# Kernel tuning notes

Hardware: AMD Instinct MI355X
Metric: run time of the kernel (lower is better)

Reference implementation:

```python
import math
import jax, jax.numpy as jnp
from jax import lax

D_MODEL = 1024
BATCH = 4
SEQ = 8192
DEPTH = 2

PLE_DIM = 256
MIX_WIDTH = D_MODEL
HEAD_DIM = 64
LRU_WIDTH = D_MODEL // 4
LRU_HEADS = LRU_WIDTH // HEAD_DIM
LRU_BLOCK = LRU_WIDTH // LRU_HEADS
LRU_C = 8.0
CONV_K = 4
ATT_WIDTH = D_MODEL // 4
ATT_HEADS = ATT_WIDTH // HEAD_DIM
ATT_BLOCK = 128
SSD_WIDTH = D_MODEL // 2
SSD_HEADS = SSD_WIDTH // HEAD_DIM
SSD_GROUPS = 2
SSD_HEADS_PER_GROUP = SSD_HEADS // SSD_GROUPS
SSD_STATE = 128
SSD_CHUNK = 128
SSD_CONV_DIM = SSD_WIDTH + 2 * SSD_GROUPS * SSD_STATE
FFN_DIM = 128 * ((8 * D_MODEL // 3 + 127) // 128)
ALPHA = (2.0 * DEPTH) ** 0.25
BETA = (8.0 * DEPTH) ** -0.25
LN_EPS = 1e-5
RMS_EPS = 1e-5
IN_SIZES = (LRU_WIDTH, LRU_WIDTH,
            ATT_WIDTH, ATT_WIDTH, ATT_WIDTH,
            ATT_HEADS,
            SSD_WIDTH, SSD_CONV_DIM, SSD_HEADS)
IN_WIDTH = sum(IN_SIZES)


def _split_points(sizes):
    pts, acc = [], 0
    for s in sizes[:-1]:
        acc += s
        pts.append(acc)
    return pts


def layer_norm(x, g, b):
    xf = x.astype(jnp.float32)
    mu = jnp.mean(xf, axis=-1, keepdims=True)
    var = jnp.mean(jnp.square(xf - mu), axis=-1, keepdims=True)
    y = (xf - mu) * lax.rsqrt(var + LN_EPS) * g.astype(jnp.float32) + b.astype(jnp.float32)
    return y.astype(x.dtype)


def swiglu(x, wg, wu, wd):
    return (jax.nn.silu(x @ wg) * (x @ wu)) @ wd


def causal_dwconv(u, w, b):
    c = u.shape[-1]
    y = lax.conv_general_dilated(u, w[:, None, :].astype(u.dtype), window_strides=(1,),
                                 padding=[(CONV_K - 1, 0)],
                                 dimension_numbers=("NWC", "WIO", "NWC"),
                                 feature_group_count=c)
    return y + b


def _lin_combine(e1, e2):
    a1, b1 = e1
    a2, b2 = e2
    return a1 * a2, a2 * b1 + b2


def rglru_block(u_raw, gate_raw, conv_w, conv_b, wa, ba, wx, bx, lam):
    bsz, s, _ = u_raw.shape
    u = causal_dwconv(u_raw, conv_w, conv_b)
    ub = u.reshape(bsz, s, LRU_HEADS, LRU_BLOCK)
    r = jax.nn.sigmoid(jnp.einsum("bshi,hij->bshj", ub, wa).reshape(bsz, s, LRU_WIDTH) + ba)
    ig = jax.nn.sigmoid(jnp.einsum("bshi,hij->bshj", ub, wx).reshape(bsz, s, LRU_WIDTH) + bx)
    log_a = -LRU_C * r.astype(jnp.float32) * jax.nn.softplus(-lam.astype(jnp.float32))
    a = jnp.exp(log_a)
    b = jnp.sqrt(-jnp.expm1(2.0 * log_a)) * (ig * u).astype(jnp.float32)
    _, h = lax.associative_scan(_lin_combine, (a, b), axis=1)
    return (h * jax.nn.gelu(gate_raw.astype(jnp.float32))).astype(u_raw.dtype)


def forgetting_attention(q, k, v, f_logit, b_f):
    bsz, s, _ = q.shape
    nblk = s // ATT_BLOCK
    log_f = jax.nn.log_sigmoid((f_logit + b_f).astype(jnp.float32))
    F = jnp.cumsum(log_f, axis=1).transpose(0, 2, 1)
    qh = q.astype(jnp.float32).reshape(bsz, s, ATT_HEADS, HEAD_DIM).transpose(0, 2, 1, 3) * (HEAD_DIM ** -0.5)
    kh = k.astype(jnp.float32).reshape(bsz, s, ATT_HEADS, HEAD_DIM).transpose(0, 2, 1, 3)
    vh = v.astype(jnp.float32).reshape(bsz, s, ATT_HEADS, HEAD_DIM).transpose(0, 2, 1, 3)
    q_blocks = qh.reshape(bsz, ATT_HEADS, nblk, ATT_BLOCK, HEAD_DIM).transpose(2, 0, 1, 3, 4)
    f_blocks = F.reshape(bsz, ATT_HEADS, nblk, ATT_BLOCK).transpose(2, 0, 1, 3)
    key_pos = jnp.arange(s)

    def one_block(args):
        qb, fb, bi = args
        logits = jnp.einsum("bhqd,bhkd->bhqk", qb, kh) + fb[..., :, None] - F[:, :, None, :]
        q_pos = bi * ATT_BLOCK + jnp.arange(ATT_BLOCK)
        logits = jnp.where(key_pos[None, :] <= q_pos[:, None], logits, -jnp.inf)
        w = jax.nn.softmax(logits, axis=-1)
        return jnp.einsum("bhqk,bhkd->bhqd", w, vh)

    out = lax.map(one_block, (q_blocks, f_blocks, jnp.arange(nblk)))
    out = out.transpose(1, 0, 3, 2, 4).reshape(bsz, s, ATT_WIDTH)
    return out.astype(q.dtype)


def segsum(x):
    t = x.shape[-1]
    xc = jnp.cumsum(x, axis=-1)
    seg = xc[..., :, None] - xc[..., None, :]
    mask = jnp.tril(jnp.ones((t, t), dtype=bool))
    return jnp.where(mask, seg, -jnp.inf)


def ssd_chunked(xs, a, bm, cm):
    bsz, s, h, p = xs.shape
    n = bm.shape[-1]
    c = s // SSD_CHUNK
    xs = xs.reshape(bsz, c, SSD_CHUNK, h, p)
    bm = bm.reshape(bsz, c, SSD_CHUNK, h, n)
    cm = cm.reshape(bsz, c, SSD_CHUNK, h, n)
    a = a.reshape(bsz, c, SSD_CHUNK, h).transpose(0, 3, 1, 2)
    a_cum = jnp.cumsum(a, axis=-1)
    L = jnp.exp(segsum(a))
    y_diag = jnp.einsum("bclhn,bcshn,bhcls,bcshp->bclhp", cm, bm, L, xs)
    decay_states = jnp.exp(a_cum[..., -1:] - a_cum)
    states = jnp.einsum("bclhn,bhcl,bclhp->bchpn", bm, decay_states, xs)
    states = jnp.concatenate([jnp.zeros_like(states[:, :1]), states], axis=1)
    decay_chunk = jnp.exp(segsum(jnp.pad(a_cum[..., -1], ((0, 0), (0, 0), (1, 0)))))
    states = jnp.einsum("bhzc,bchpn->bzhpn", decay_chunk, states)[:, :-1]
    y_off = jnp.einsum("bclhn,bchpn,bhcl->bclhp", cm, states, jnp.exp(a_cum))
    return (y_diag + y_off).reshape(bsz, s, h, p)


def ssd_mixer(z, xbc_raw, dt_raw, conv_w, conv_b, dt_bias, a_log, d_skip, norm_g):
    bsz, s, _ = z.shape
    xbc = jax.nn.silu(causal_dwconv(xbc_raw, conv_w, conv_b)).astype(jnp.float32)
    xs, bm, cm = jnp.split(xbc, [SSD_WIDTH, SSD_WIDTH + SSD_GROUPS * SSD_STATE], axis=-1)
    dt = jax.nn.softplus((dt_raw + dt_bias).astype(jnp.float32))
    A = -jnp.exp(a_log.astype(jnp.float32))
    xs_h = xs.reshape(bsz, s, SSD_HEADS, HEAD_DIM)
    bm_h = jnp.repeat(bm.reshape(bsz, s, SSD_GROUPS, SSD_STATE), SSD_HEADS_PER_GROUP, axis=2)
    cm_h = jnp.repeat(cm.reshape(bsz, s, SSD_GROUPS, SSD_STATE), SSD_HEADS_PER_GROUP, axis=2)
    y = ssd_chunked(xs_h * dt[..., None], A * dt, bm_h, cm_h)
    y = y + d_skip.astype(jnp.float32)[:, None] * xs_h
    y = y.reshape(bsz, s, SSD_WIDTH) * jax.nn.silu(z.astype(jnp.float32))
    yg = y.reshape(bsz, s, SSD_GROUPS, SSD_WIDTH // SSD_GROUPS)
    yg = yg * lax.rsqrt(jnp.mean(jnp.square(yg), axis=-1, keepdims=True) + RMS_EPS)
    y = yg.reshape(bsz, s, SSD_WIDTH) * norm_g.astype(jnp.float32)
    return y.astype(z.dtype)


def setup_inputs(seed: int = 0) -> dict:
    key = jax.random.key(seed)
    ks = iter(jax.random.split(key, 33))
    f32 = jnp.float32

    def nrm(shape, scale):
        return scale * jax.random.normal(next(ks), shape, f32)

    def gain(shape):
        return 1.0 + nrm(shape, 0.02)

    d = DEPTH
    out = {}
    out["x"] = nrm((BATCH, SEQ, D_MODEL), 1.0)
    out["p"] = nrm((DEPTH, BATCH, SEQ, PLE_DIM), 1.0)
    out["ln1_g"] = gain((d, D_MODEL))
    out["ln1_b"] = nrm((d, D_MODEL), 0.02)
    out["ffn1_wg"] = nrm((d, D_MODEL, FFN_DIM), BETA * D_MODEL ** -0.5)
    out["ffn1_wu"] = nrm((d, D_MODEL, FFN_DIM), BETA * D_MODEL ** -0.5)
    out["ffn1_wd"] = nrm((d, FFN_DIM, D_MODEL), BETA * FFN_DIM ** -0.5)
    out["w_in"] = nrm((d, D_MODEL, IN_WIDTH), D_MODEL ** -0.5)
    out["lru_conv_w"] = nrm((d, CONV_K, LRU_WIDTH), CONV_K ** -0.5)
    out["lru_conv_b"] = nrm((d, LRU_WIDTH), 0.02)
    out["lru_wa"] = nrm((d, LRU_HEADS, LRU_BLOCK, LRU_BLOCK), LRU_BLOCK ** -0.5)
    out["lru_ba"] = nrm((d, LRU_WIDTH), 0.02)
    out["lru_wx"] = nrm((d, LRU_HEADS, LRU_BLOCK, LRU_BLOCK), LRU_BLOCK ** -0.5)
    out["lru_bx"] = nrm((d, LRU_WIDTH), 0.02)
    a_c = jax.random.uniform(next(ks), (d, LRU_WIDTH), f32, 0.9, 0.999)
    a0 = a_c ** (1.0 / LRU_C)
    out["lru_lambda"] = jnp.log(a0) - jnp.log1p(-a0)
    out["fox_bf"] = 3.0 + nrm((d, ATT_HEADS), 0.1)
    out["ssd_conv_w"] = nrm((d, CONV_K, SSD_CONV_DIM), CONV_K ** -0.5)
    out["ssd_conv_b"] = nrm((d, SSD_CONV_DIM), 0.02)
    dt0 = jnp.exp(jax.random.uniform(next(ks), (d, SSD_HEADS), f32, math.log(1e-3), math.log(1e-1)))
    out["ssd_dt_bias"] = dt0 + jnp.log(-jnp.expm1(-dt0))
    out["ssd_a_log"] = jnp.log(jax.random.uniform(next(ks), (d, SSD_HEADS), f32, 1.0, 16.0))
    out["ssd_d"] = gain((d, SSD_HEADS))
    out["ssd_norm_g"] = gain((d, SSD_WIDTH))
    out["w_out"] = nrm((d, MIX_WIDTH, D_MODEL), BETA * MIX_WIDTH ** -0.5)
    out["ln2_g"] = gain((d, D_MODEL))
    out["ln2_b"] = nrm((d, D_MODEL), 0.02)
    out["ffn2_wg"] = nrm((d, D_MODEL, FFN_DIM), BETA * D_MODEL ** -0.5)
    out["ffn2_wu"] = nrm((d, D_MODEL, FFN_DIM), BETA * D_MODEL ** -0.5)
    out["ffn2_wd"] = nrm((d, FFN_DIM, D_MODEL), BETA * FFN_DIM ** -0.5)
    out["ln3_g"] = gain((d, D_MODEL))
    out["ln3_b"] = nrm((d, D_MODEL), 0.02)
    out["pe_proj"] = nrm((d, PLE_DIM, D_MODEL), BETA * PLE_DIM ** -0.5)
    out["pe_gate_w"] = nrm((d, D_MODEL, D_MODEL), D_MODEL ** -0.5)
    out["pe_gate_b"] = nrm((d, D_MODEL), 0.02)
    return out


def reference(x, p, ln1_g, ln1_b, ffn1_wg, ffn1_wu, ffn1_wd, w_in,
              lru_conv_w, lru_conv_b, lru_wa, lru_ba, lru_wx, lru_bx, lru_lambda,
              fox_bf, ssd_conv_w, ssd_conv_b, ssd_dt_bias, ssd_a_log, ssd_d, ssd_norm_g,
              w_out, ln2_g, ln2_b, ffn2_wg, ffn2_wu, ffn2_wd, ln3_g, ln3_b,
              pe_proj, pe_gate_w, pe_gate_b):
    pts = _split_points(IN_SIZES)
    for i in range(DEPTH):
        x = layer_norm(ALPHA * x + 0.5 * swiglu(x, ffn1_wg[i], ffn1_wu[i], ffn1_wd[i]), ln1_g[i], ln1_b[i])
        h = x @ w_in[i]
        u_lru, g_lru, q, k, v, f_logit, z, xbc, dt_raw = jnp.split(h, pts, axis=-1)
        y_a = rglru_block(u_lru, g_lru, lru_conv_w[i], lru_conv_b[i], lru_wa[i], lru_ba[i],
                          lru_wx[i], lru_bx[i], lru_lambda[i])
        y_b = forgetting_attention(q, k, v, f_logit, fox_bf[i])
        y_c = ssd_mixer(z, xbc, dt_raw, ssd_conv_w[i], ssd_conv_b[i], ssd_dt_bias[i],
                        ssd_a_log[i], ssd_d[i], ssd_norm_g[i])
        mix = jnp.concatenate([y_a, y_b, y_c], axis=-1) @ w_out[i]
        x = layer_norm(ALPHA * x + mix, ln2_g[i], ln2_b[i])
        x = layer_norm(ALPHA * x + 0.5 * swiglu(x, ffn2_wg[i], ffn2_wu[i], ffn2_wd[i]), ln3_g[i], ln3_b[i])
        x = x + jax.nn.sigmoid(x @ pe_gate_w[i] + pe_gate_b[i]) * (p[i] @ pe_proj[i])
    return x
```

## Files before the change

kernel.hip:

```cpp
#include <hip/hip_runtime.h>
#include <hip/hip_cooperative_groups.h>
#include <cstdio>
#include <cstdint>
namespace cg = cooperative_groups;
typedef unsigned short bf16;
constexpr int M = 32768, SEQ = 8192, D = 1024, FF = 2816, NIN = 3072, HBW = 2816, NTH = 512;
constexpr int HB_U = 0, HB_G = 256, HB_Q = 512, HB_K = 768, HB_V = 1024, HB_Z = 1280, HB_X = 1792;
constexpr float ALPHA = 1.4142135623730951f, LN_EPS = 1e-5f, RMS_EPS = 1e-5f, LOG2E = 1.4426950408889634f;
constexpr size_t MiB = 1u << 20;
constexpr size_t WS_W0 = 1 * MiB, WS_WL = 44 * MiB;
constexpr size_t OFF_UP1 = 0, OFF_DN1 = 11 * MiB, OFF_WIN = 16 * MiB + MiB / 2, OFF_WOUT = 22 * MiB + MiB / 2, OFF_UP2 = 24 * MiB + MiB / 2, OFF_DN2 = 35 * MiB + MiB / 2,
                 OFF_GATE = 41 * MiB, OFF_PROJ = 43 * MiB, OFF_LRUW = 43 * MiB + MiB / 2;
constexpr size_t WS_XBA = 89 * MiB, WS_XBB = 153 * MiB, WS_H = 217 * MiB, WS_SMALL = 393 * MiB, WS_YCAT = 395 * MiB, WS_MISC = 459 * MiB, WS_PB = 460 * MiB, WS_END = 492 * MiB;
constexpr size_t WS_STATE = WS_XBA;
constexpr size_t MISC_AGG = 0, MISC_CARRY = 512 * 1024, MISC_ATOT = 768 * 1024;
constexpr int LDS_BYTES = 147456;

struct KP { const float* in[33]; float* out; unsigned char* ws; };
__device__ __forceinline__ const float* kp_in(const KP& P, int i) { asm volatile("" : "+s"(i)); return P.in[i]; }
#define PIN(P, i) kp_in((P), (i))
__device__ __forceinline__ unsigned char* kp_ws(const KP& P) { int i = 0; asm volatile("" : "+s"(i)); return *(unsigned char* const*)((const char*)&P.ws + i); }
__device__ __forceinline__ float* kp_out(const KP& P) { int i = 0; asm volatile("" : "+s"(i)); return *(float* const*)((const char*)&P.out + i); }

__device__ __forceinline__ int lane_id_asm() { int l; asm volatile("v_mbcnt_lo_u32_b32 %0, -1, 0\n\tv_mbcnt_hi_u32_b32 %0, -1, %0" : "=v"(l)); return l; }
// ... 288 lines not shown
        asm volatile("s_waitcnt vmcnt(0)" ::: "memory");
        __hip_atomic_fetch_add(ctr, 1u, __ATOMIC_RELAXED, __HIP_MEMORY_SCOPE_AGENT);
        while (__hip_atomic_load(ctr, __ATOMIC_RELAXED, __HIP_MEMORY_SCOPE_AGENT) < target) __builtin_amdgcn_s_sleep(2);
        __builtin_amdgcn_fence(__ATOMIC_ACQUIRE, "agent");
        asm volatile("s_waitcnt vmcnt(0)" ::: "memory");
    }
    __syncthreads();
}
DI float shx(float v, int mask, int lane) { return __builtin_bit_cast(float, __builtin_amdgcn_ds_bpermute((lane ^ mask) << 2, __builtin_bit_cast(int, v))); }
DI float shup(float v, int o, int lane) { return __builtin_bit_cast(float, __builtin_amdgcn_ds_bpermute(((lane - o) & 63) << 2, __builtin_bit_cast(int, v))); }
DI float wave_sum(float v, int lane) {
#pragma unroll
    for (int o = 1; o < 64; o <<= 1) v += shx(v, o, lane);
    return v;
}
DI float softplusf(float v) { return fmaxf(v, 0.f) + log1pf(__expf(-fabsf(v))); }
DI float sigmoidf_(float v) { return 1.0f / (1.0f + __expf(-v)); }
DI int crow(int r, int hi) { return (r & 3) + 8 * (r >> 2) + 4 * hi; }
DI bf16x8 pack8(float a0, float a1, float a2, float a3, float a4, float a5, float a6, float a7) {
    u32x4 w; w.x = pk2(a0, a1); w.y = pk2(a2, a3); w.z = pk2(a4, a5); w.w = pk2(a6, a7); return __builtin_bit_cast(bf16x8, w);
}

DI void transpose_item(const float* W, int K, int N, bf16* WT, int mode, LAS float* scr, int item, int lane) {
    const int nblk = N / 32, kb = item / nblk, nb = item % nblk, k0 = 64 * kb, n0 = 32 * nb;
#pragma unroll 8
    for (int i = 0; i < 32; ++i) { const int kk = 2 * i + (lane >> 5); scr[kk * 33 + (lane & 31)] = W[(size_t)(k0 + kk) * N + n0 + (lane & 31)]; }
    asm volatile("s_waitcnt lgkmcnt(0)" ::: "memory");
    const int c = lane & 7;
    const int rbase = (mode == 0) ? n0 : (256 * (n0 >> 7) + (n0 & 127) + (mode == 2 ? 128 : 0));
#pragma unroll
// ... 76 lines not shown
    {
        const bf16* qp = hb + (rowbase + q0 + qi) * HBW + HB_Q + 64 * h + 8 * hi;
#pragma unroll
        for (int d0 = 0; d0 < 4; ++d0) { const u32x4 w = *(const u32x4*)(qp + 16 * d0);
            qf[d0] = pack8(bflo(w.x) * C2, bfhi(w.x) * C2, bflo(w.y) * C2, bfhi(w.y) * C2, bflo(w.z) * C2, bfhi(w.z) * C2, bflo(w.w) * C2, bfhi(w.w) * C2); }
    }
    const float fq2 = Fs[q0 + qi];
    float mrun = -1e30f, lrun = 0.f;
    f32x16 ot0, ot1;
#pragma unroll
    for (int r = 0; r < 16; ++r) { ot0[r] = 0.f; ot1[r] = 0.f; }
    const int ntiles = 4 * (qb + 1);
    const int krow = tid >> 3, kch = tid & 7, vrow = tid & 63, vch = tid >> 6;
    const bf16* kg = hb + (rowbase + krow) * HBW + HB_K + 64 * h + 8 * kch;
    const bf16* vg = hb + (rowbase + vrow) * HBW + HB_V + 64 * h + 8 * vch;
    u32x4 kreg = *(const u32x4*)kg, vreg = *(const u32x4*)vg;
    const int a = lane & 31, pa = (a & 0x13) | ((a & 4) << 1) | ((a & 8) >> 1);
    __syncthreads();
#define AT_STORE(buf) do { LAS unsigned char* Kb_ = lds + AT_KV + (buf) * AT_TILE; LAS unsigned char* Vb_ = lds + AT_KV + 2 * AT_TILE + (buf) * AT_TILE; \
        *(LAS u32x4*)(Kb_ + krow * 144 + 16 * kch) = kreg; \
        LAS unsigned short* vp_ = (LAS unsigned short*)(Vb_ + (8 * vch) * 144 + 2 * vrow); \
        vp_[0 * 72] = (unsigned short)(vreg.x & 0xffffu); vp_[1 * 72] = (unsigned short)(vreg.x >> 16); vp_[2 * 72] = (unsigned short)(vreg.y & 0xffffu); vp_[3 * 72] = (unsigned short)(vreg.y >> 16); \
        vp_[4 * 72] = (unsigned short)(vreg.z & 0xffffu); vp_[5 * 72] = (unsigned short)(vreg.z >> 16); vp_[6 * 72] = (unsigned short)(vreg.w & 0xffffu); vp_[7 * 72] = (unsigned short)(vreg.w >> 16); } while (0)
    AT_STORE(0);
    __syncthreads();
    for (int jt = 0; jt < ntiles; ++jt) {
        const int buf = jt & 1;
        if (jt + 1 < ntiles) { kreg = *(const u32x4*)(kg + (size_t)(jt + 1) * 64 * HBW); vreg = *(const u32x4*)(vg + (size_t)(jt + 1) * 64 * HBW); }
        if (64 * jt <= q0 + 31) {
            LAS const unsigned char* Kb = lds + AT_KV + buf * AT_TILE; LAS const unsigned char* Vb = lds + AT_KV + 2 * AT_TILE + buf * AT_TILE;
            f32x16 sp[2];
#pragma unroll
            for (int p = 0; p < 2; ++p) {
                LAS const float* fk = Fs + 64 * jt + 32 * p + 8 * hi;
                const f32x4 f0 = *(LAS const f32x4*)fk, f1 = *(LAS const f32x4*)(fk + 4), f2 = *(LAS const f32x4*)(fk + 16), f3 = *(LAS const f32x4*)(fk + 20);
#pragma unroll
                for (int j = 0; j < 4; ++j) { sp[p][j] = fq2 - f0[j]; sp[p][4 + j] = fq2 - f1[j]; sp[p][8 + j] = fq2 - f2[j]; sp[p][12 + j] = fq2 - f3[j]; }
#pragma unroll
                for (int d0 = 0; d0 < 4; ++d0) {
                    const bf16x8 kf = *(LAS const bf16x8*)(Kb + (32 * p + pa) * 144 + (16 * d0 + 8 * hi) * 2);
                    sp[p] = MFMA32(kf, qf[d0], sp[p]);
                }
            }
            if (64 * jt + 63 > q0) {
                const int qabs = q0 + qi;
#pragma unroll
                for (int p = 0; p < 2; ++p)
#pragma unroll
                    for (int r = 0; r < 16; ++r) { const int kv = 64 * jt + 32 * p + 16 * (r >> 3) + 8 * hi + (r & 7); if (kv > qabs) sp[p][r] = -1e30f; }
            }
            float mx = sp[0][0];
#pragma unroll
            for (int r = 1; r < 16; ++r) mx = fmaxf(mx, sp[0][r]);
#pragma unroll
            for (int r = 0; r < 16; ++r) mx = fmaxf(mx, sp[1][r]);
            mx = fmaxf(mx, shx(mx, 32, lane));
            const float mn = fmaxf(mrun, mx), alpha = __builtin_amdgcn_exp2f(mrun - mn);
            mrun = mn;
            float ls = 0.f;
#pragma unroll
            for (int p = 0; p < 2; ++p)
#pragma unroll
                for (int r = 0; r < 16; ++r) { const float e = __builtin_amdgcn_exp2f(sp[p][r] - mn); sp[p][r] = e; ls += e; }
            lrun = lrun * alpha + ls;
#pragma unroll
            for (int r = 0; r < 16; ++r) { ot0[r] *= alpha; ot1[r] *= alpha; }
            bf16x8 pf[4];
#pragma unroll
            for (int c = 0; c < 4; ++c) { const int p = c >> 1, s8 = 8 * (c & 1);
                pf[c] = pack8(sp[p][s8 + 0], sp[p][s8 + 1], sp[p][s8 + 2], sp[p][s8 + 3], sp[p][s8 + 4], sp[p][s8 + 5], sp[p][s8 + 6], sp[p][s8 + 7]); }
#pragma unroll
            for (int c = 0; c < 4; ++c) {
                const bf16x8 v0 = *(LAS const bf16x8*)(Vb + (a) * 144 + (16 * c + 8 * hi) * 2);
                const bf16x8 v1 = *(LAS const bf16x8*)(Vb + (32 + a) * 144 + (16 * c + 8 * hi) * 2);
                ot0 = MFMA32(v0, pf[c], ot0); ot1 = MFMA32(v1, pf[c], ot1);
            }
        }
        if (jt + 1 < ntiles) AT_STORE(buf ^ 1);
        __syncthreads();
    }
#undef AT_STORE
    lrun += shx(lrun, 32, lane);
    const float inv = 1.0f / lrun;
    bf16* yp = ycat + (rowbase + q0 + qi) * D + 256 + 64 * h + 4 * hi;
#pragma unroll
    for (int g = 0; g < 4; ++g) {
        u32x2 w0; w0.x = pk2(ot0[4 * g] * inv, ot0[4 * g + 1] * inv); w0.y = pk2(ot0[4 * g + 2] * inv, ot0[4 * g + 3] * inv);
        u32x2 w1; w1.x = pk2(ot1[4 * g] * inv, ot1[4 * g + 1] * inv); w1.y = pk2(ot1[4 * g + 2] * inv, ot1[4 * g + 3] * inv);
        *(u32x2*)(yp + 8 * g) = w0; *(u32x2*)(yp + 32 + 8 * g) = w1;
    }
}
DI void attn_block(const KP& P, int L, LAS unsigned char* lds, int u, int tid, int lane, int wid) {
    const int bh = u >> 4, j = u & 15, b = bh >> 2, h = bh & 3;
// ... 11 lines not shown
    float incl = run;
#pragma unroll
    for (int o = 1; o < 64; o <<= 1) { const float t = shup(incl, o, lane); if (lane >= o) incl += t; }
    if (lane == 63) red[wid] = incl;
    __syncthreads();
    float base = incl - run;
    for (int w = 0; w < wid; ++w) base += red[w];
    if (s0 < n) {
#pragma unroll
        for (int i = 0; i < 16; ++i) Fs[s0 + i] = (base + loc[i]) * LOG2E;
    }
    __syncthreads();
    attn_unit(hb, ycat, lds, b, h, 31 - j, tid, lane, wid);
    attn_unit(hb, ycat, lds, b, h, j, tid, lane, wid);
}
constexpr int LR_UF = 16896, LR_AS = LR_UF + 32768, LR_BS = LR_AS + 32768;
DI float gelu_tanh(float x) { const float y = 0.7978845608028654f * (x + 0.044715f * x * x * x); const float t = 1.0f - 2.0f / (__expf(2.0f * y) + 1.0f); return 0.5f * x * (1.0f + t); }
template <bool PASS2>
DI void lru_unit(const KP& P, int L, LAS unsigned char* lds, int b, int c, int tid, int lane, int wid) {
    const bf16* hb = (const bf16*)(kp_ws(P) + WS_H); bf16* ycat = (bf16*)(kp_ws(P) + WS_YCAT);
    float* agg = (float*)(kp_ws(P) + WS_MISC + MISC_AGG); const float* carry = (const float*)(kp_ws(P) + WS_MISC + MISC_CARRY);
    const float* cw = PIN(P, 8) + (size_t)L * 4 * 256; const float* cb = PIN(P, 9) + (size_t)L * 256;
    const float* ba = PIN(P, 11) + (size_t)L * 256; const float* bx = PIN(P, 13) + (size_t)L * 256; const float* lam = PIN(P, 14) + (size_t)L * 256;
    const bf16* waT = (const bf16*)(kp_ws(P) + WS_W0 + (size_t)L * WS_WL + OFF_LRUW); const bf16* wxT = waT + 16384;
    LAS unsigned short* Ubf = (LAS unsigned short*)lds; LAS float* Uf = (LAS float*)(lds + LR_UF); LAS float* As = (LAS float*)(lds + LR_AS); LAS float* Bs = (LAS float*)(lds + LR_BS);
    const int ch = tid & 255, half = tid >> 8, hi = lane >> 5;
    const float w0 = cw[ch], w1 = cw[256 + ch], w2 = cw[512 + ch], w3 = cw[768 + ch], cbias = cb[ch];
    const int hd = wid >> 1, nh = wid & 1, nn = 32 * nh + (lane & 31), chn = 64 * hd + nn;
    bf16x8 wfa[4], wfx[4];
#pragma unroll
    for (int kc = 0; kc < 4; ++kc) { wfa[kc] = *(const bf16x8*)(waT + (hd * 64 + nn) * 64 + 16 * kc + 8 * hi); wfx[kc] = *(const bf16x8*)(wxT + (hd * 64 + nn) * 64 + 16 * kc + 8 * hi); }
    const float ba_c = ba[chn], bx_c = bx[chn], spl = 8.0f * softplusf(-lam[chn]);
    float hstate = 0.f, aprod = 1.f;
    if (PASS2) hstate = carry[((size_t)b * 64 + c) * 256 + ch];
    const size_t t0 = (size_t)b * SEQ + 128 * c;
    __syncthreads();
    for (int sub = 0; sub < 4; ++sub) {
        const size_t ts = t0 + 32 * sub; const int tt = 16 * half, pos = 128 * c + 32 * sub + tt;
        {
            const bf16* up = hb + (ts + tt) * HBW + HB_U + ch;
            float rm3 = (pos >= 3) ? bf2f(*(up - 3 * HBW)) : 0.f, rm2 = (pos >= 2) ? bf2f(*(up - 2 * HBW)) : 0.f, rm1 = (pos >= 1) ? bf2f(*(up - 1 * HBW)) : 0.f;
#pragma unroll 4
            for (int i = 0; i < 16; ++i) { const float cur = bf2f(up[(size_t)i * HBW]); const float uu = w0 * rm3 + w1 * rm2 + w2 * rm1 + w3 * cur + cbias; rm3 = rm2; rm2 = rm1; rm1 = cur;
                Uf[(tt + i) * 256 + ch] = uu; Ubf[(tt + i) * 264 + ch] = (unsigned short)(pk2(uu, 0.f) & 0xffffu); }
        }
        __syncthreads();
        {
            f32x16 ga, gx;
#pragma unroll
            for (int r = 0; r < 16; ++r) { ga[r] = 0.f; gx[r] = 0.f; }
#pragma unroll
            for (int kc = 0; kc < 4; ++kc) { const bf16x8 af = *(LAS const bf16x8*)((LAS const unsigned char*)Ubf + (lane & 31) * 528 + (64 * hd + 16 * kc + 8 * hi) * 2);
                ga = MFMA32(af, wfa[kc], ga); gx = MFMA32(af, wfx[kc], gx); }
#pragma unroll
            for (int r = 0; r < 16; ++r) { const int t = crow(r, hi); const float uu = Uf[t * 256 + chn];
                const float rg = sigmoidf_(ga[r] + ba_c), ig = sigmoidf_(gx[r] + bx_c), la = -spl * rg;
                As[t * 256 + chn] = __expf(la); Bs[t * 256 + chn] = sqrtf(fmaxf(-expm1f(2.0f * la), 0.f)) * ig * uu; }
        }
        __syncthreads();
        if (tid < 256) {
#pragma unroll 8
            for (int t = 0; t < 32; ++t) { const float av = As[t * 256 + ch], bv = Bs[t * 256 + ch]; hstate = av * hstate + bv; aprod *= av;
                if (PASS2) { const float gt = bf2f(hb[(ts + t) * HBW + HB_G + ch]); ycat[(ts + t) * D + ch] = (bf16)(pk2(hstate * gelu_tanh(gt), 0.f) & 0xffffu); } }
        }
        __syncthreads();
    }
    if (!PASS2 && tid < 256) { agg[(((size_t)b * 64 + c) * 256 + ch) * 2] = aprod; agg[(((size_t)b * 64 + c) * 256 + ch) * 2 + 1] = hstate; }
}
DI void lru_carry(const KP& P, int tid, int bxo) {
    const float* agg = (const float*)(kp_ws(P) + WS_MISC + MISC_AGG); float* carry = (float*)(kp_ws(P) + WS_MISC + MISC_CARRY);
    const int e = bxo * NTH + tid;
    if (e < 1024) { const int b = e >> 8, ch = e & 255; float h = 0.f;
        for (int c = 0; c < 64; ++c) { const size_t i = ((size_t)b * 64 + c) * 256 + ch; carry[i] = h; h = agg[2 * i] * h + agg[2 * i + 1]; } }
}
constexpr int SD_XT = 0, SD_B = 69632, SD_C = 104448, SD_DT = 139264, SD_AC = 141312, SD_FR = 143360;
template <bool PASS2>
DI void ssd_conv(const KP& P, int L, LAS unsigned char* lds, int b, int c, int g, int tid) {
    const bf16* hb = (const bf16*)(kp_ws(P) + WS_H);
    if (!PASS2 && tid >= 384) return;
    const int cc = tid < 256 ? 256 * g + tid : (tid < 384 ? 512 + 128 * g + (tid - 256) : 768 + 128 * g + (tid - 384));
    const float* cw = PIN(P, 16) + (size_t)L * 4 * 1024 + cc; const float cbias = PIN(P, 17)[(size_t)L * 1024 + cc];
    const float w0 = cw[0], w1 = cw[1024], w2 = cw[2048], w3 = cw[3072];
    const size_t t0 = (size_t)b * SEQ + 128 * c;
    const bf16* up = hb + t0 * HBW + HB_X + cc;
    float rm3 = 0.f, rm2 = 0.f, rm1 = 0.f;
    if (c > 0) { rm3 = bf2f(*(up - 3 * HBW)); rm2 = bf2f(*(up - 2 * HBW)); rm1 = bf2f(*(up - 1 * HBW)); }
    for (int t8 = 0; t8 < 16; ++t8) {
        float v[8];
#pragma unroll
        for (int i = 0; i < 8; ++i) { const float cur = bf2f(up[(size_t)(8 * t8 + i) * HBW]); const float y = w0 * rm3 + w1 * rm2 + w2 * rm1 + w3 * cur + cbias; rm3 = rm2; rm2 = rm1; rm1 = cur;
            v[i] = y * sigmoidf_(y); }
        if (tid < 256) { u32x4 w; w.x = pk2(v[0], v[1]); w.y = pk2(v[2], v[3]); w.z = pk2(v[4], v[5]); w.w = pk2(v[6], v[7]); *(LAS u32x4*)(lds + SD_XT + tid * 272 + 16 * t8) = w; }
        else if (!PASS2) { u32x4 w; w.x = pk2(v[0], v[1]); w.y = pk2(v[2], v[3]); w.z = pk2(v[4], v[5]); w.w = pk2(v[6], v[7]); *(LAS u32x4*)(lds + SD_B + (tid - 256) * 272 + 16 * t8) = w; }
        else { LAS unsigned short* d = (LAS unsigned short*)(lds + (tid < 384 ? SD_B : SD_C)) + (tid < 384 ? tid - 256 : tid - 384);
#pragma unroll
            for (int i = 0; i < 8; ++i) d[(8 * t8 + i) * 136] = (unsigned short)(pk2(v[i], 0.f) & 0xffffu); }
    }
}
DI void ssd_dt(const KP& P, int L, LAS unsigned char* lds, int b, int c, int g, int tid, int lane, int wid) {
    const float* sm = (const float*)(kp_ws(P) + WS_SMALL);
    LAS float* dtS = (LAS float*)(lds + SD_DT); LAS float* acS = (LAS float*)(lds + SD_AC);
    const size_t t0 = (size_t)b * SEQ + 128 * c;
    { const int hh = tid >> 7, t = tid & 127, hg = 4 * g + hh;
      const float dtv = softplusf(sm[(t0 + t) * 16 + 4 + hg] + PIN(P, 18)[L * 8 + hg]); dtS[hh * 128 + t] = dtv; acS[hh * 128 + t] = -__expf(PIN(P, 19)[L * 8 + hg]) * dtv; }
    __syncthreads();
    if (wid < 4) { const float a0 = acS[wid * 128 + 2 * lane], a1 = acS[wid * 128 + 2 * lane + 1]; const float s = a0 + a1; float incl = s;
#pragma unroll
        for (int o = 1; o < 64; o <<= 1) { const float t = shup(incl, o, lane); if (lane >= o) incl += t; }
        const float ex = incl - s; acS[wid * 128 + 2 * lane] = ex + a0; acS[wid * 128 + 2 * lane + 1] = ex + s; }
    __syncthreads();
}
// ... 32 lines not shown
    const int NT = Go * NTH;
    for (int e = bxo * NTH + tid; e < 4 * 8 * 8192; e += NT) {
        const int b = e >> 16, hg = (e >> 13) & 7, pn = e & 8191;
        float* ptr = state + ((size_t)b * 64 * 8 + hg) * 8192 + pn; const float* at = atot + (size_t)b * 64 * 8 + hg;
        float E = 0.f;
        for (int c = 0; c < 64; c += 8) {
            float s[8], dk[8];
#pragma unroll
            for (int i = 0; i < 8; ++i) { s[i] = ptr[(size_t)(c + i) * 8 * 8192]; dk[i] = __expf(at[(c + i) * 8]); }
#pragma unroll
            for (int i = 0; i < 8; ++i) { ptr[(size_t)(c + i) * 8 * 8192] = E; E = dk[i] * E + s[i]; }
        }
    }
}
DI void ssd_pass2(const KP& P, int L, LAS unsigned char* lds, int b, int c, int g, int tid, int lane, int wid) {
    const bf16* hb = (const bf16*)(kp_ws(P) + WS_H); bf16* ycat = (bf16*)(kp_ws(P) + WS_YCAT);
    const float* state = (const float*)(kp_ws(P) + WS_STATE);
    LAS float* dtS = (LAS float*)(lds + SD_DT); LAS float* acS = (LAS float*)(lds + SD_AC); LAS float* red = (LAS float*)(lds + SD_FR);
    __syncthreads();
    ssd_conv<true>(P, L, lds, b, c, g, tid);
    ssd_dt(P, L, lds, b, c, g, tid, lane, wid);
    const int lb = wid & 3, hp = wid >> 2, a = lane & 31, hi = lane >> 5, pa = (a & 0x13) | ((a & 4) << 1) | ((a & 8) >> 1);
    const int ll = 32 * lb + a;
    const size_t t0 = (size_t)b * SEQ + 128 * c;
    f32x16 yk[2][2];
#pragma unroll
    for (int hq = 0; hq < 2; ++hq)
#pragma unroll
        for (int pb = 0; pb < 2; ++pb)
#pragma unroll
            for (int r = 0; r < 16; ++r) yk[hq][pb][r] = 0.f;
    for (int sb = 0; sb <= lb; ++sb) {
// ... 23 lines not shown
#pragma unroll
                for (int pb = 0; pb < 2; ++pb) { const bf16x8 xf = *(LAS const bf16x8*)(lds + SD_XT + (64 * hh + 32 * pb + a) * 272 + sbase * 2); yk[hq][pb] = MFMA32(xf, mf, yk[hq][pb]); }
            }
        }
    }
    float ss = 0.f;
#pragma unroll
    for (int hq = 0; hq < 2; ++hq) {
        const int hh = 2 * hp + hq, hg = 4 * g + hh;
        const float acl = acS[hh * 128 + ll];
        f32x16 yo[2];
#pragma unroll
        for (int pb = 0; pb < 2; ++pb)
#pragma unroll
            for (int r = 0; r < 16; ++r) yo[pb][r] = 0.f;
        const float* eg = state + ((((size_t)b * 64 + c) * 8 + hg) * 64) * 128;
#pragma unroll 2
        for (int kc = 0; kc < 8; ++kc) {
            const bf16x8 cf = *(LAS const bf16x8*)(lds + SD_C + ll * 272 + (16 * kc + 8 * hi) * 2);
#pragma unroll
            for (int pb = 0; pb < 2; ++pb) { const float* ep = eg + (size_t)(32 * pb + a) * 128 + 16 * kc + 8 * hi; const f32x4 e0 = *(const f32x4*)ep, e1 = *(const f32x4*)(ep + 4);
                const bf16x8 ef = pack8(e0[0], e0[1], e0[2], e0[3], e1[0], e1[1], e1[2], e1[3]); yo[pb] = MFMA32(ef, cf, yo[pb]); }
        }
        const float eal = __expf(acl), dsk = PIN(P, 20)[L * 8 + hg];
#pragma unroll
        for (int pb = 0; pb < 2; ++pb)
#pragma unroll
            for (int q4 = 0; q4 < 4; ++q4) {
                const int p0 = 32 * pb + 8 * q4 + 4 * hi;
                const u32x2 zw = *(const u32x2*)(hb + (t0 + ll) * HBW + HB_Z + 256 * g + 64 * hh + p0);
                const float zz[4] = {bflo(zw.x), bfhi(zw.x), bflo(zw.y), bfhi(zw.y)};
#pragma unroll
                for (int j = 0; j < 4; ++j) { const int r = 4 * q4 + j;
                    const float xs = bf2f(*(LAS const unsigned short*)(lds + SD_XT + (64 * hh + p0 + j) * 272 + ll * 2));
                    float y = yk[hq][pb][r] + eal * yo[pb][r] + dsk * xs; y = y * (zz[j] * sigmoidf_(zz[j])); yk[hq][pb][r] = y; ss += y * y; }
            }
    }
    ss += shx(ss, 32, lane);
    if (hi == 0) red[hp * 128 + ll] = ss;
    __syncthreads();
    const float rstd = 1.0f / sqrtf((red[ll] + red[128 + ll]) * (1.0f / 256.0f) + RMS_EPS);
    const float* ng = PIN(P, 21) + (size_t)L * 512 + 256 * g;
#pragma unroll
    for (int hq = 0; hq < 2; ++hq)
#pragma unroll
        for (int pb = 0; pb < 2; ++pb)
#pragma unroll
            for (int q4 = 0; q4 < 4; ++q4) { const int hh = 2 * hp + hq, p0 = 32 * pb + 8 * q4 + 4 * hi; const f32x4 gg = *(const f32x4*)(ng + 64 * hh + p0);
                u32x2 w; w.x = pk2(yk[hq][pb][4 * q4] * rstd * gg[0], yk[hq][pb][4 * q4 + 1] * rstd * gg[1]); w.y = pk2(yk[hq][pb][4 * q4 + 2] * rstd * gg[2], yk[hq][pb][4 * q4 + 3] * rstd * gg[3]);
                *(u32x2*)(ycat + (t0 + ll) * D + 512 + 256 * g + 64 * hh + p0) = w; }
}
#define GEMM_PHASE(EpiT, Aptr, Bptr, Nn, Kk, Eobj) do { pg8::Gemm g_{(const pg8::bf16_t*)(Aptr), (const pg8::bf16_t*)(Bptr), M, (Nn), (Kk)}; int G_o = (int)gridDim.x, c_o = (int)blockIdx.x; asm volatile("" : "+s"(G_o), "+s"(c_o)); pg8::StaticOrder S_; S_.init(M, (Nn), G_o, c_o); \
    pg8::gemm_phase<EpiT, pg8::StaticOrder, true, true>(lds, g_, S_, (Eobj), wid_s * 64 + lane_id_asm()); } while (0)

#define TID_NEW int wid_o = wid_s, bxo = (int)blockIdx.x, Go = (int)gridDim.x; asm volatile("" : "+s"(wid_o), "+s"(bxo), "+s"(Go)); const int wid = wid_o, lane = lane_id_asm(), tid = wid * 64 + lane
#define GBARK(k) do { grid_bar((unsigned*)kp_ws(P), (unsigned)(L * 13 + (k)) * (unsigned)gridDim.x, wid_s * 64 + lane_id_asm()); } while (0)
#define G Go
#define bx bxo
#define ws kp_ws(P)
#define xbA ((bf16*)(ws + WS_XBA))
#define xbB ((bf16*)(ws + WS_XBB))
#define Hb ((bf16*)(ws + WS_H))
#define sm ((float*)(ws + WS_SMALL))
#define ycat ((bf16*)(ws + WS_YCAT))
#define Pf ((float*)(ws + WS_H))
#define xo kp_out(P)

template <int L>
__device__ __forceinline__ void layer_fwd(const KP& P, LAS unsigned char* lds, const int wid_s) {
#define wl (ws + WS_W0 + (size_t)L * WS_WL)
#ifndef NO_G1
        { pg8::EpiSwiGLU E{&P}; GEMM_PHASE(pg8::EpiSwiGLU, xbA, wl + OFF_UP1, 2 * FF, D, E); }
#endif
        GBARK(1);
#ifndef NO_G2
        { pg8::EpiResid E{&P, L == 0 ? 1 : 0, 0.5f}; GEMM_PHASE(pg8::EpiResid, Hb, wl + OFF_DN1, D, FF, E); }
#endif
        GBARK(2);
#ifndef NO_LN
        { TID_NEW; ln_phase(xo, PIN(P, 2) + L * D, PIN(P, 3) + L * D, xbB, lane, wid, bxo, Go); }
#endif
        GBARK(3);
#ifndef NO_G3
        { pg8::EpiIn E{&P}; GEMM_PHASE(pg8::EpiIn, xbB, wl + OFF_WIN, NIN, D, E); }
#endif
        GBARK(4);
#ifndef NO_ATTN
        { TID_NEW; for (int u = bx; u < 256; u += G) attn_block(P, L, lds, u, tid, lane, wid);
        }
#endif
#ifndef NO_SSD1
        { TID_NEW; for (int u = bx; u < 512; u += G) ssd_pass1(P, L, lds, u >> 7, (u >> 1) & 63, u & 1, tid, lane, wid);
        }
#endif
#ifndef NO_LRU
        { TID_NEW; for (int u = bx; u < 256; u += G) lru_unit<false>(P, L, lds, u >> 6, u & 63, tid, lane, wid);
        }
#endif
        GBARK(5);
#ifndef NO_REC
        { TID_NEW; ssd_rec(P, tid, bxo, Go); lru_carry(P, tid, bxo); }
#endif
        GBARK(6);
#ifndef NO_SSD2
        { TID_NEW; for (int u = bx; u < 512; u += G) ssd_pass2(P, L, lds, u >> 7, (u >> 1) & 63, u & 1, tid, lane, wid);
        }
#endif
#ifndef NO_LRU
        { TID_NEW; for (int u = bx; u < 256; u += G) lru_unit<true>(P, L, lds, u >> 6, u & 63, tid, lane, wid);
        }
#endif
        GBARK(7);
#ifndef NO_G4
        { pg8::EpiResid E{&P, 0, 1.0f}; GEMM_PHASE(pg8::EpiResid, ycat, wl + OFF_WOUT, D, D, E); }
#endif
        GBARK(8);
#ifndef NO_LN
        { TID_NEW; ln_phase(xo, PIN(P, 23) + L * D, PIN(P, 24) + L * D, xbA, lane, wid, bxo, Go); }
#endif
        GBARK(9);
#ifndef NO_G5
        { pg8::EpiSwiGLU E{&P}; GEMM_PHASE(pg8::EpiSwiGLU, xbA, wl + OFF_UP2, 2 * FF, D, E); }
#endif
        GBARK(10);
#ifndef NO_G6
        { pg8::EpiResid E{&P, 0, 0.5f}; GEMM_PHASE(pg8::EpiResid, Hb, wl + OFF_DN2, D, FF, E); }
#endif
        GBARK(11);
#ifndef NO_LN
        { TID_NEW; ln_phase(xo, PIN(P, 28) + L * D, PIN(P, 29) + L * D, xbB, lane, wid, bxo, Go); }
#endif
#ifndef NO_G7
        { pg8::EpiF32 E{&P}; GEMM_PHASE(pg8::EpiF32, ws + WS_PB + (size_t)L * M * 256 * 2, wl + OFF_PROJ, D, 256, E); }
#endif
        GBARK(12);
#ifndef NO_G8
        { pg8::EpiPE E{&P, L}; GEMM_PHASE(pg8::EpiPE, xbB, wl + OFF_GATE, D, D, E); }
// ... 50 lines not shown
```

Baseline: 5.077 ms.

## Vectorize LRU/SSD conv loads, reverse attention tile order with skip, stage gates in LDS

The attention loop now walks key tiles from the diagonal backwards, and it skips the softmax/PV work for a tile when every score in the wave sits far below the running max. The LRU and SSD depthwise convolutions now load 8 channels per thread as 16-byte vectors and compute them in registers, replacing per-element scalar bf16 loads. LRU pass 2 prefetches its gate values into LDS. Probe duplicates of phases are added under ifdef flags, and the threshold skip approximates tiles whose contribution is negligible.

```diff
diff --git a/kernel.hip b/kernel.hip
--- a/kernel.hip
+++ b/kernel.hip
@@ -326,6 +326,7 @@
     for (int o = 1; o < 64; o <<= 1) v += shx(v, o, lane);
     return v;
 }
+DI float bfsel(const u32x4& w, int j) { const unsigned x = (j >> 1) == 0 ? w.x : ((j >> 1) == 1 ? w.y : ((j >> 1) == 2 ? w.z : w.w)); return (j & 1) ? bfhi(x) : bflo(x); }
 DI float softplusf(float v) { return fmaxf(v, 0.f) + log1pf(__expf(-fabsf(v))); }
 DI float sigmoidf_(float v) { return 1.0f / (1.0f + __expf(-v)); }
 DI int crow(int r, int hi) { return (r & 3) + 8 * (r >> 2) + 4 * hi; }
@@ -432,7 +433,7 @@
     const int krow = tid >> 3, kch = tid & 7, vrow = tid & 63, vch = tid >> 6;
     const bf16* kg = hb + (rowbase + krow) * HBW + HB_K + 64 * h + 8 * kch;
     const bf16* vg = hb + (rowbase + vrow) * HBW + HB_V + 64 * h + 8 * vch;
-    u32x4 kreg = *(const u32x4*)kg, vreg = *(const u32x4*)vg;
+    u32x4 kreg = *(const u32x4*)(kg + (size_t)(ntiles - 1) * 64 * HBW), vreg = *(const u32x4*)(vg + (size_t)(ntiles - 1) * 64 * HBW);
     const int a = lane & 31, pa = (a & 0x13) | ((a & 4) << 1) | ((a & 8) >> 1);
     __syncthreads();
 #define AT_STORE(buf) do { LAS unsigned char* Kb_ = lds + AT_KV + (buf) * AT_TILE; LAS unsigned char* Vb_ = lds + AT_KV + 2 * AT_TILE + (buf) * AT_TILE; \
@@ -442,9 +443,9 @@
         vp_[4 * 72] = (unsigned short)(vreg.z & 0xffffu); vp_[5 * 72] = (unsigned short)(vreg.z >> 16); vp_[6 * 72] = (unsigned short)(vreg.w & 0xffffu); vp_[7 * 72] = (unsigned short)(vreg.w >> 16); } while (0)
     AT_STORE(0);
     __syncthreads();
-    for (int jt = 0; jt < ntiles; ++jt) {
-        const int buf = jt & 1;
-        if (jt + 1 < ntiles) { kreg = *(const u32x4*)(kg + (size_t)(jt + 1) * 64 * HBW); vreg = *(const u32x4*)(vg + (size_t)(jt + 1) * 64 * HBW); }
+    for (int it = 0; it < ntiles; ++it) {
+        const int jt = ntiles - 1 - it, buf = it & 1;
+        if (it + 1 < ntiles) { kreg = *(const u32x4*)(kg + (size_t)(jt - 1) * 64 * HBW); vreg = *(const u32x4*)(vg + (size_t)(jt - 1) * 64 * HBW); }
         if (64 * jt <= q0 + 31) {
             LAS const unsigned char* Kb = lds + AT_KV + buf * AT_TILE; LAS const unsigned char* Vb = lds + AT_KV + 2 * AT_TILE + buf * AT_TILE;
             f32x16 sp[2];
@@ -473,6 +474,7 @@
 #pragma unroll
             for (int r = 0; r < 16; ++r) mx = fmaxf(mx, sp[1][r]);
             mx = fmaxf(mx, shx(mx, 32, lane));
+            if (__builtin_amdgcn_ballot_w64(mx >= mrun - 40.0f) != 0ull) {
             const float mn = fmaxf(mrun, mx), alpha = __builtin_amdgcn_exp2f(mrun - mn);
             mrun = mn;
             float ls = 0.f;
@@ -493,8 +495,9 @@
                 const bf16x8 v1 = *(LAS const bf16x8*)(Vb + (32 + a) * 144 + (16 * c + 8 * hi) * 2);
                 ot0 = MFMA32(v0, pf[c], ot0); ot1 = MFMA32(v1, pf[c], ot1);
             }
-        }
-        if (jt + 1 < ntiles) AT_STORE(buf ^ 1);
+            }
+        }
+        if (it + 1 < ntiles) AT_STORE(buf ^ 1);
         __syncthreads();
     }
 #undef AT_STORE
@@ -536,7 +539,7 @@
     attn_unit(hb, ycat, lds, b, h, 31 - j, tid, lane, wid);
     attn_unit(hb, ycat, lds, b, h, j, tid, lane, wid);
 }
-constexpr int LR_UF = 16896, LR_AS = LR_UF + 32768, LR_BS = LR_AS + 32768;
+constexpr int LR_UF = 16896, LR_AS = LR_UF + 32768, LR_BS = LR_AS + 32768, LR_GS = LR_BS + 32768;
 DI float gelu_tanh(float x) { const float y = 0.7978845608028654f * (x + 0.044715f * x * x * x); const float t = 1.0f - 2.0f / (__expf(2.0f * y) + 1.0f); return 0.5f * x * (1.0f + t); }
 template <bool PASS2>
 DI void lru_unit(const KP& P, int L, LAS unsigned char* lds, int b, int c, int tid, int lane, int wid) {
@@ -545,9 +548,13 @@
     const float* cw = PIN(P, 8) + (size_t)L * 4 * 256; const float* cb = PIN(P, 9) + (size_t)L * 256;
     const float* ba = PIN(P, 11) + (size_t)L * 256; const float* bx = PIN(P, 13) + (size_t)L * 256; const float* lam = PIN(P, 14) + (size_t)L * 256;
     const bf16* waT = (const bf16*)(kp_ws(P) + WS_W0 + (size_t)L * WS_WL + OFF_LRUW); const bf16* wxT = waT + 16384;
-    LAS unsigned short* Ubf = (LAS unsigned short*)lds; LAS float* Uf = (LAS float*)(lds + LR_UF); LAS float* As = (LAS float*)(lds + LR_AS); LAS float* Bs = (LAS float*)(lds + LR_BS);
-    const int ch = tid & 255, half = tid >> 8, hi = lane >> 5;
-    const float w0 = cw[ch], w1 = cw[256 + ch], w2 = cw[512 + ch], w3 = cw[768 + ch], cbias = cb[ch];
+    LAS unsigned char* Ubf = lds; LAS float* Uf = (LAS float*)(lds + LR_UF); LAS float* As = (LAS float*)(lds + LR_AS); LAS float* Bs = (LAS float*)(lds + LR_BS);
+    LAS unsigned short* Gs = (LAS unsigned short*)(lds + LR_GS);
+    const int ch = tid & 255, hi = lane >> 5;
+    const int cg = tid & 31, t2 = tid >> 5;
+    float w0[8], w1[8], w2[8], w3[8], cbv[8];
+#pragma unroll
+    for (int j = 0; j < 8; ++j) { w0[j] = cw[8 * cg + j]; w1[j] = cw[256 + 8 * cg + j]; w2[j] = cw[512 + 8 * cg + j]; w3[j] = cw[768 + 8 * cg + j]; cbv[j] = cb[8 * cg + j]; }
     const int hd = wid >> 1, nh = wid & 1, nn = 32 * nh + (lane & 31), chn = 64 * hd + nn;
     bf16x8 wfa[4], wfx[4];
 #pragma unroll
@@ -556,23 +563,34 @@
     float hstate = 0.f, aprod = 1.f;
     if (PASS2) hstate = carry[((size_t)b * 64 + c) * 256 + ch];
     const size_t t0 = (size_t)b * SEQ + 128 * c;
+    u32x4 raw[5]; u32x4 graw[2];
+#define LRU_LOAD(sub_) do { const size_t ts_ = t0 + 32 * (sub_); const int pos_ = 128 * c + 32 * (sub_) + 2 * t2; const bf16* up_ = hb + (ts_ + 2 * t2) * HBW + HB_U + 8 * cg; \
+        _Pragma("unroll") for (int i_ = 0; i_ < 3; ++i_) raw[i_] = (pos_ + i_ - 3 >= 0) ? *(const u32x4*)(up_ + (ptrdiff_t)(i_ - 3) * HBW) : (u32x4){0u, 0u, 0u, 0u}; \
+        raw[3] = *(const u32x4*)up_; raw[4] = *(const u32x4*)(up_ + HBW); \
+        if (PASS2) { const bf16* gp_ = hb + (ts_ + t2) * HBW + HB_G + 8 * cg; graw[0] = *(const u32x4*)gp_; graw[1] = *(const u32x4*)(gp_ + (size_t)16 * HBW); } } while (0)
+    LRU_LOAD(0);
     __syncthreads();
     for (int sub = 0; sub < 4; ++sub) {
-        const size_t ts = t0 + 32 * sub; const int tt = 16 * half, pos = 128 * c + 32 * sub + tt;
-        {
-            const bf16* up = hb + (ts + tt) * HBW + HB_U + ch;
-            float rm3 = (pos >= 3) ? bf2f(*(up - 3 * HBW)) : 0.f, rm2 = (pos >= 2) ? bf2f(*(up - 2 * HBW)) : 0.f, rm1 = (pos >= 1) ? bf2f(*(up - 1 * HBW)) : 0.f;
-#pragma unroll 4
-            for (int i = 0; i < 16; ++i) { const float cur = bf2f(up[(size_t)i * HBW]); const float uu = w0 * rm3 + w1 * rm2 + w2 * rm1 + w3 * cur + cbias; rm3 = rm2; rm2 = rm1; rm1 = cur;
-                Uf[(tt + i) * 256 + ch] = uu; Ubf[(tt + i) * 264 + ch] = (unsigned short)(pk2(uu, 0.f) & 0xffffu); }
-        }
+        const size_t ts = t0 + 32 * sub;
+#pragma unroll
+        for (int q = 0; q < 2; ++q) {
+            float o[8];
+#pragma unroll
+            for (int j = 0; j < 8; ++j) o[j] = w0[j] * bfsel(raw[q], j) + w1[j] * bfsel(raw[q + 1], j) + w2[j] * bfsel(raw[q + 2], j) + w3[j] * bfsel(raw[q + 3], j) + cbv[j];
+            const int t = 2 * t2 + q;
+            *(LAS f32x4*)(Uf + t * 256 + 8 * cg) = (f32x4){o[0], o[1], o[2], o[3]}; *(LAS f32x4*)(Uf + t * 256 + 8 * cg + 4) = (f32x4){o[4], o[5], o[6], o[7]};
+            u32x4 w; w.x = pk2(o[0], o[1]); w.y = pk2(o[2], o[3]); w.z = pk2(o[4], o[5]); w.w = pk2(o[6], o[7]);
+            *(LAS u32x4*)(Ubf + t * 528 + 16 * cg) = w;
+        }
+        if (PASS2) { *(LAS u32x4*)((LAS unsigned char*)Gs + t2 * 512 + 16 * cg) = graw[0]; *(LAS u32x4*)((LAS unsigned char*)Gs + (t2 + 16) * 512 + 16 * cg) = graw[1]; }
+        if (sub < 3) LRU_LOAD(sub + 1);
         __syncthreads();
         {
             f32x16 ga, gx;
 #pragma unroll
             for (int r = 0; r < 16; ++r) { ga[r] = 0.f; gx[r] = 0.f; }
 #pragma unroll
-            for (int kc = 0; kc < 4; ++kc) { const bf16x8 af = *(LAS const bf16x8*)((LAS const unsigned char*)Ubf + (lane & 31) * 528 + (64 * hd + 16 * kc + 8 * hi) * 2);
+            for (int kc = 0; kc < 4; ++kc) { const bf16x8 af = *(LAS const bf16x8*)(Ubf + (lane & 31) * 528 + (64 * hd + 16 * kc + 8 * hi) * 2);
                 ga = MFMA32(af, wfa[kc], ga); gx = MFMA32(af, wfx[kc], gx); }
 #pragma unroll
             for (int r = 0; r < 16; ++r) { const int t = crow(r, hi); const float uu = Uf[t * 256 + chn];
@@ -583,10 +601,11 @@
         if (tid < 256) {
 #pragma unroll 8
             for (int t = 0; t < 32; ++t) { const float av = As[t * 256 + ch], bv = Bs[t * 256 + ch]; hstate = av * hstate + bv; aprod *= av;
-                if (PASS2) { const float gt = bf2f(hb[(ts + t) * HBW + HB_G + ch]); ycat[(ts + t) * D + ch] = (bf16)(pk2(hstate * gelu_tanh(gt), 0.f) & 0xffffu); } }
+                if (PASS2) { const float gt = bf2f(Gs[t * 256 + ch]); ycat[(ts + t) * D + ch] = (bf16)(pk2(hstate * gelu_tanh(gt), 0.f) & 0xffffu); } }
         }
         __syncthreads();
     }
+#undef LRU_LOAD
     if (!PASS2 && tid < 256) { agg[(((size_t)b * 64 + c) * 256 + ch) * 2] = aprod; agg[(((size_t)b * 64 + c) * 256 + ch) * 2 + 1] = hstate; }
 }
 DI void lru_carry(const KP& P, int tid, int bxo) {
@@ -599,24 +618,42 @@
 template <bool PASS2>
 DI void ssd_conv(const KP& P, int L, LAS unsigned char* lds, int b, int c, int g, int tid) {
     const bf16* hb = (const bf16*)(kp_ws(P) + WS_H);
-    if (!PASS2 && tid >= 384) return;
-    const int cc = tid < 256 ? 256 * g + tid : (tid < 384 ? 512 + 128 * g + (tid - 256) : 768 + 128 * g + (tid - 384));
-    const float* cw = PIN(P, 16) + (size_t)L * 4 * 1024 + cc; const float cbias = PIN(P, 17)[(size_t)L * 1024 + cc];
-    const float w0 = cw[0], w1 = cw[1024], w2 = cw[2048], w3 = cw[3072];
+    const int cg = tid & 63, tr = tid >> 6;
+    if (!PASS2 && cg >= 48) return;
+    const int cc = cg < 32 ? 256 * g + 8 * cg : (cg < 48 ? 512 + 128 * g + 8 * (cg - 32) : 768 + 128 * g + 8 * (cg - 48));
     const size_t t0 = (size_t)b * SEQ + 128 * c;
-    const bf16* up = hb + t0 * HBW + HB_X + cc;
-    float rm3 = 0.f, rm2 = 0.f, rm1 = 0.f;
-    if (c > 0) { rm3 = bf2f(*(up - 3 * HBW)); rm2 = bf2f(*(up - 2 * HBW)); rm1 = bf2f(*(up - 1 * HBW)); }
-    for (int t8 = 0; t8 < 16; ++t8) {
-        float v[8];
-#pragma unroll
-        for (int i = 0; i < 8; ++i) { const float cur = bf2f(up[(size_t)(8 * t8 + i) * HBW]); const float y = w0 * rm3 + w1 * rm2 + w2 * rm1 + w3 * cur + cbias; rm3 = rm2; rm2 = rm1; rm1 = cur;
-            v[i] = y * sigmoidf_(y); }
-        if (tid < 256) { u32x4 w; w.x = pk2(v[0], v[1]); w.y = pk2(v[2], v[3]); w.z = pk2(v[4], v[5]); w.w = pk2(v[6], v[7]); *(LAS u32x4*)(lds + SD_XT + tid * 272 + 16 * t8) = w; }
-        else if (!PASS2) { u32x4 w; w.x = pk2(v[0], v[1]); w.y = pk2(v[2], v[3]); w.z = pk2(v[4], v[5]); w.w = pk2(v[6], v[7]); *(LAS u32x4*)(lds + SD_B + (tid - 256) * 272 + 16 * t8) = w; }
-        else { LAS unsigned short* d = (LAS unsigned short*)(lds + (tid < 384 ? SD_B : SD_C)) + (tid < 384 ? tid - 256 : tid - 384);
-#pragma unroll
-            for (int i = 0; i < 8; ++i) d[(8 * t8 + i) * 136] = (unsigned short)(pk2(v[i], 0.f) & 0xffffu); }
+    const bf16* up = hb + (t0 + 16 * tr) * HBW + HB_X + cc;
+    u32x4 raw[19];
+    const bool has_prev = (c > 0) || (tr > 0);
+#pragma unroll
+    for (int i = 0; i < 3; ++i) raw[i] = has_prev ? *(const u32x4*)(up + (ptrdiff_t)(i - 3) * HBW) : (u32x4){0u, 0u, 0u, 0u};
+#pragma unroll
+    for (int i = 0; i < 16; ++i) raw[3 + i] = *(const u32x4*)(up + (size_t)i * HBW);
+    const float* cw = PIN(P, 16) + (size_t)L * 4 * 1024 + cc; const float* cbp = PIN(P, 17) + (size_t)L * 1024 + cc;
+    if (!PASS2 || cg < 32) {
+        LAS unsigned char* dst = lds + (cg < 32 ? SD_XT + (8 * cg) * 272 : SD_B + (8 * (cg - 32)) * 272) + 32 * tr;
+#pragma unroll
+        for (int j = 0; j < 8; ++j) {
+            const float w0 = cw[j], w1 = cw[1024 + j], w2 = cw[2048 + j], w3 = cw[3072 + j], bb = cbp[j];
+            float o[16];
+#pragma unroll
+            for (int i = 0; i < 16; ++i) { const float y = w0 * bfsel(raw[i], j) + w1 * bfsel(raw[i + 1], j) + w2 * bfsel(raw[i + 2], j) + w3 * bfsel(raw[i + 3], j) + bb; o[i] = y * sigmoidf_(y); }
+            u32x4 wa, wb; wa.x = pk2(o[0], o[1]); wa.y = pk2(o[2], o[3]); wa.z = pk2(o[4], o[5]); wa.w = pk2(o[6], o[7]); wb.x = pk2(o[8], o[9]); wb.y = pk2(o[10], o[11]); wb.z = pk2(o[12], o[13]); wb.w = pk2(o[14], o[15]);
+            *(LAS u32x4*)(dst + j * 272) = wa; *(LAS u32x4*)(dst + j * 272 + 16) = wb;
+        }
+    } else {
+        LAS unsigned char* dst = lds + (cg < 48 ? SD_B + 16 * (cg - 32) : SD_C + 16 * (cg - 48)) + (16 * tr) * 272;
+        float w0[8], w1[8], w2[8], w3[8], bb[8];
+#pragma unroll
+        for (int j = 0; j < 8; ++j) { w0[j] = cw[j]; w1[j] = cw[1024 + j]; w2[j] = cw[2048 + j]; w3[j] = cw[3072 + j]; bb[j] = cbp[j]; }
+#pragma unroll
+        for (int i = 0; i < 16; ++i) {
+            float o[8];
+#pragma unroll
+            for (int j = 0; j < 8; ++j) { const float y = w0[j] * bfsel(raw[i], j) + w1[j] * bfsel(raw[i + 1], j) + w2[j] * bfsel(raw[i + 2], j) + w3[j] * bfsel(raw[i + 3], j) + bb[j]; o[j] = y * sigmoidf_(y); }
+            u32x4 w; w.x = pk2(o[0], o[1]); w.y = pk2(o[2], o[3]); w.z = pk2(o[4], o[5]); w.w = pk2(o[6], o[7]);
+            *(LAS u32x4*)(dst + i * 272) = w;
+        }
     }
 }
 DI void ssd_dt(const KP& P, int L, LAS unsigned char* lds, int b, int c, int g, int tid, int lane, int wid) {
@@ -679,8 +716,6 @@
     }
 }
 DI void ssd_pass2(const KP& P, int L, LAS unsigned char* lds, int b, int c, int g, int tid, int lane, int wid) {
-    const bf16* hb = (const bf16*)(kp_ws(P) + WS_H); bf16* ycat = (bf16*)(kp_ws(P) + WS_YCAT);
-    const float* state = (const float*)(kp_ws(P) + WS_STATE);
     LAS float* dtS = (LAS float*)(lds + SD_DT); LAS float* acS = (LAS float*)(lds + SD_AC); LAS float* red = (LAS float*)(lds + SD_FR);
     __syncthreads();
     ssd_conv<true>(P, L, lds, b, c, g, tid);
@@ -734,7 +769,7 @@
         for (int pb = 0; pb < 2; ++pb)
 #pragma unroll
             for (int r = 0; r < 16; ++r) yo[pb][r] = 0.f;
-        const float* eg = state + ((((size_t)b * 64 + c) * 8 + hg) * 64) * 128;
+        const float* eg = (const float*)(kp_ws(P) + WS_STATE) + ((((size_t)b * 64 + c) * 8 + hg) * 64) * 128;
 #pragma unroll 2
         for (int kc = 0; kc < 8; ++kc) {
             const bf16x8 cf = *(LAS const bf16x8*)(lds + SD_C + ll * 272 + (16 * kc + 8 * hi) * 2);
@@ -743,6 +778,7 @@
                 const bf16x8 ef = pack8(e0[0], e0[1], e0[2], e0[3], e1[0], e1[1], e1[2], e1[3]); yo[pb] = MFMA32(ef, cf, yo[pb]); }
         }
         const float eal = __expf(acl), dsk = PIN(P, 20)[L * 8 + hg];
+        const bf16* hb = (const bf16*)(kp_ws(P) + WS_H);
 #pragma unroll
         for (int pb = 0; pb < 2; ++pb)
 #pragma unroll
@@ -760,7 +796,7 @@
     if (hi == 0) red[hp * 128 + ll] = ss;
     __syncthreads();
     const float rstd = 1.0f / sqrtf((red[ll] + red[128 + ll]) * (1.0f / 256.0f) + RMS_EPS);
-    const float* ng = PIN(P, 21) + (size_t)L * 512 + 256 * g;
+    const float* ng = PIN(P, 21) + (size_t)L * 512 + 256 * g; bf16* ycat = (bf16*)(kp_ws(P) + WS_YCAT);
 #pragma unroll
     for (int hq = 0; hq < 2; ++hq)
 #pragma unroll
@@ -791,6 +827,9 @@
 #define wl (ws + WS_W0 + (size_t)L * WS_WL)
 #ifndef NO_G1
         { pg8::EpiSwiGLU E{&P}; GEMM_PHASE(pg8::EpiSwiGLU, xbA, wl + OFF_UP1, 2 * FF, D, E); }
+#ifdef PROBE_A
+        { pg8::EpiSwiGLU E{&P}; GEMM_PHASE(pg8::EpiSwiGLU, xbA, wl + OFF_UP1, 2 * FF, D, E); }
+#endif
 #endif
         GBARK(1);
 #ifndef NO_G2
@@ -808,12 +847,22 @@
 #ifndef NO_ATTN
         { TID_NEW; for (int u = bx; u < 256; u += G) attn_block(P, L, lds, u, tid, lane, wid);
         }
+#ifdef PROBE_B
+        { TID_NEW; for (int u = bx; u < 256; u += G) attn_block(P, L, lds, u, tid, lane, wid);
+        }
+#endif
 #endif
 #ifndef NO_SSD1
         { TID_NEW; for (int u = bx; u < 512; u += G) ssd_pass1(P, L, lds, u >> 7, (u >> 1) & 63, u & 1, tid, lane, wid);
         }
 #endif
 #ifndef NO_LRU
+        { TID_NEW; for (int u = bx; u < 256; u += G) lru_unit<false>(P, L, lds, u >> 6, u & 63, tid, lane, wid);
+        }
+#endif
+#ifdef PROBE_C
+        { TID_NEW; for (int u = bx; u < 512; u += G) ssd_pass1(P, L, lds, u >> 7, (u >> 1) & 63, u & 1, tid, lane, wid);
+        }
         { TID_NEW; for (int u = bx; u < 256; u += G) lru_unit<false>(P, L, lds, u >> 6, u & 63, tid, lane, wid);
         }
 #endif
@@ -830,6 +879,12 @@
         { TID_NEW; for (int u = bx; u < 256; u += G) lru_unit<true>(P, L, lds, u >> 6, u & 63, tid, lane, wid);
         }
 #endif
+#ifdef PROBE_C
+        { TID_NEW; for (int u = bx; u < 512; u += G) ssd_pass2(P, L, lds, u >> 7, (u >> 1) & 63, u & 1, tid, lane, wid);
+        }
+        { TID_NEW; for (int u = bx; u < 256; u += G) lru_unit<true>(P, L, lds, u >> 6, u & 63, tid, lane, wid);
+        }
+#endif
         GBARK(7);
 #ifndef NO_G4
         { pg8::EpiResid E{&P, 0, 1.0f}; GEMM_PHASE(pg8::EpiResid, ycat, wl + OFF_WOUT, D, D, E); }
@@ -841,6 +896,9 @@
         GBARK(9);
 #ifndef NO_G5
         { pg8::EpiSwiGLU E{&P}; GEMM_PHASE(pg8::EpiSwiGLU, xbA, wl + OFF_UP2, 2 * FF, D, E); }
+#ifdef PROBE_A
+        { pg8::EpiSwiGLU E{&P}; GEMM_PHASE(pg8::EpiSwiGLU, xbA, wl + OFF_UP2, 2 * FF, D, E); }
+#endif
 #endif
         GBARK(10);
 #ifndef NO_G6
```

New measurement: 4.863 ms. 4.2% less time.
